# Kernel tuning notes

Measured on AMD Instinct MI355X. Metric: run time of the kernel, lower is better.

Reference implementation:

```python
import math
import jax, jax.numpy as jnp
from jax import lax
import numpy as np

D_MODEL = 2048
BATCH = 1
SEQ = 16384
DEPTH = 2

CHUNK = 64
SSM_WIDTH = D_MODEL // 2
SSM_GROUP = 16
SSM_GROUPS = SSM_WIDTH // SSM_GROUP
SSM_STATE = 64
SSM_DT_MIN = 0.001
SSM_DT_MAX = 0.1
GDN_HEADS = 8
GDN_DK = 128
GDN_DV = 128
GDN_KDIM = GDN_HEADS * GDN_DK
GDN_VDIM = GDN_HEADS * GDN_DV
GDN_CONV_CH = 2 * GDN_KDIM + GDN_VDIM
CONV_WIDTH = 4
GDN_DT_MIN = 0.001
GDN_DT_MAX = 0.1
GDN_A_MAX = 16.0
FFN_HIDDEN = -(-8 * D_MODEL // (3 * 256)) * 256
IN_SIZES = (SSM_WIDTH, GDN_KDIM, GDN_KDIM, GDN_VDIM, GDN_VDIM, GDN_HEADS, GDN_HEADS, D_MODEL, D_MODEL)
PROJ_IN = sum(IN_SIZES)
DEEPNORM_ALPHA = (2 * DEPTH) ** 0.25
DEEPNORM_BETA = (8 * DEPTH) ** -0.25
LN_EPS = 1e-5
NORM_EPS = 1e-6


def layer_norm(x, gain=None, bias=None):
    xf = x.astype(jnp.float32)
    mu = xf.mean(-1, keepdims=True)
    var = jnp.square(xf - mu).mean(-1, keepdims=True)
    y = (xf - mu) * lax.rsqrt(var + LN_EPS)
    if gain is not None:
        y = y * gain.astype(jnp.float32) + bias.astype(jnp.float32)
    return y.astype(x.dtype)


def causal_dwconv(x, w):
    k = w.shape[0]
    xp = jnp.pad(x, ((0, 0), (k - 1, 0), (0, 0)))
    return lax.conv_general_dilated(xp, w.astype(x.dtype)[:, None, :], window_strides=(1,), padding='VALID',
                                    dimension_numbers=('NWC', 'WIO', 'NWC'), feature_group_count=x.shape[-1])


def s5_mixer(u, lam_re, lam_im, log_dt, b_re, b_im, c_re, c_im, d_skip, w_glu, b_glu):
    f32 = jnp.float32
    bsz, seq, _ = u.shape
    uf = u.astype(f32).reshape(bsz, seq, SSM_GROUPS, SSM_GROUP)
    lr, li = lam_re.astype(f32), lam_im.astype(f32)
    dt = jnp.exp(log_dt.astype(f32))[:, None]
    mag = jnp.exp(lr * dt)
    ang = li * dt
    ab_re, ab_im = mag * jnp.cos(ang), mag * jnp.sin(ang)
    den = lr * lr + li * li
    nr, ni = ab_re - 1.0, ab_im
    f_re = (nr * lr + ni * li) / den
    f_im = (ni * lr - nr * li) / den
    br, bi = b_re.astype(f32), b_im.astype(f32)
    bb_re = f_re[..., None] * br - f_im[..., None] * bi
    bb_im = f_re[..., None] * bi + f_im[..., None] * br
    bu_re = jnp.einsum('blgh,gph->blgp', uf, bb_re)
    bu_im = jnp.einsum('blgh,gph->blgp', uf, bb_im)
    a_re = jnp.broadcast_to(ab_re, bu_re.shape)
    a_im = jnp.broadcast_to(ab_im, bu_im.shape)

    def combine(e1, e2):
        a1r, a1i, b1r, b1i = e1
        a2r, a2i, b2r, b2i = e2
        return (a2r * a1r - a2i * a1i, a2r * a1i + a2i * a1r,
                a2r * b1r - a2i * b1i + b2r, a2r * b1i + a2i * b1r + b2i)

    _, _, xs_re, xs_im = lax.associative_scan(combine, (a_re, a_im, bu_re, bu_im), axis=1)
    y = (jnp.einsum('blgp,ghp->blgh', xs_re, c_re.astype(f32))
         - jnp.einsum('blgp,ghp->blgh', xs_im, c_im.astype(f32)))
    y = y.reshape(bsz, seq, SSM_WIDTH) + d_skip.astype(f32) * uf.reshape(bsz, seq, SSM_WIDTH)
    z = jax.nn.gelu(y)
    y = z * jax.nn.sigmoid(z @ w_glu.astype(f32) + b_glu.astype(f32))
    return y.astype(u.dtype)


def chunk_gated_delta_rule(q, k, v, beta, g):
    bsz, seq, nh, dk = q.shape
    dv = v.shape[-1]
    nc = seq // CHUNK

    def to_chunks(t):
        return t.reshape(bsz, nc, CHUNK, nh, -1).transpose(0, 3, 1, 2, 4)

    q, k, v = to_chunks(q), to_chunks(k), to_chunks(v)
    beta = beta.reshape(bsz, nc, CHUNK, nh).transpose(0, 3, 1, 2)
    g_cum = jnp.cumsum(g.reshape(bsz, nc, CHUNK, nh).transpose(0, 3, 1, 2), axis=-1)
    causal = jnp.tril(jnp.ones((CHUNK, CHUNK), dtype=bool))
    strict = jnp.tril(jnp.ones((CHUNK, CHUNK), dtype=bool), k=-1)
    diff = g_cum[..., :, None] - g_cum[..., None, :]
    decay = jnp.exp(jnp.where(causal, diff, -jnp.inf))
    k_beta = k * beta[..., None]
    m = jnp.where(strict, jnp.einsum('bhnid,bhnjd->bhnij', k_beta, k) * decay, 0.0)
    eye = jnp.eye(CHUNK, dtype=jnp.float32)
    t_inv = lax.linalg.triangular_solve(eye + m, jnp.broadcast_to(eye, m.shape), left_side=True,
                                        lower=True, unit_diagonal=True)
    u = jnp.einsum('bhnij,bhnjd->bhnid', t_inv, v * beta[..., None])
    w = jnp.einsum('bhnij,bhnjd->bhnid', t_inv, k_beta * jnp.exp(g_cum)[..., None])
    attn = jnp.einsum('bhnid,bhnjd->bhnij', q, k) * decay
    q_dec = q * jnp.exp(g_cum)[..., None]
    k_tail = k * jnp.exp(g_cum[..., -1:] - g_cum)[..., None]
    g_last = jnp.exp(g_cum[..., -1])

    def step(state, xs):
        u_c, w_c, attn_c, qd_c, kt_c, gl_c = xs
        v_new = u_c - jnp.einsum('bhcd,bhde->bhce', w_c, state)
        o_c = jnp.einsum('bhcd,bhde->bhce', qd_c, state) + jnp.einsum('bhij,bhje->bhie', attn_c, v_new)
        state = state * gl_c[..., None, None] + jnp.einsum('bhcd,bhce->bhde', kt_c, v_new)
        return state, o_c

    xs = tuple(jnp.moveaxis(t, 2, 0) for t in (u, w, attn, q_dec, k_tail, g_last))
    s0 = jnp.zeros((bsz, nh, dk, dv), jnp.float32)
    _, o = lax.scan(step, s0, xs)
    return o.transpose(1, 0, 3, 2, 4).reshape(bsz, seq, nh, dv)


def gated_deltanet(q, k, v, z, beta_logit, a_logit, conv_w, a_log, dt_bias, norm_w):
    f32 = jnp.float32
    bsz, seq, _ = q.shape
    qkv = jax.nn.silu(causal_dwconv(jnp.concatenate([q, k, v], axis=-1), conv_w)).astype(f32)
    q, k, v = jnp.split(qkv, [GDN_KDIM, 2 * GDN_KDIM], axis=-1)
    q = q.reshape(bsz, seq, GDN_HEADS, GDN_DK)
    k = k.reshape(bsz, seq, GDN_HEADS, GDN_DK)
    v = v.reshape(bsz, seq, GDN_HEADS, GDN_DV)
    q = q * lax.rsqrt(jnp.sum(q * q, -1, keepdims=True) + NORM_EPS) * (GDN_DK ** -0.5)
    k = k * lax.rsqrt(jnp.sum(k * k, -1, keepdims=True) + NORM_EPS)
    beta = jax.nn.sigmoid(beta_logit.astype(f32))
    g = -jnp.exp(a_log.astype(f32)) * jax.nn.softplus(a_logit.astype(f32) + dt_bias.astype(f32))
    o = chunk_gated_delta_rule(q, k, v, beta, g)
    o = o * lax.rsqrt(jnp.mean(o * o, -1, keepdims=True) + NORM_EPS) * norm_w.astype(f32)
    o = o * jax.nn.silu(z.astype(f32).reshape(bsz, seq, GDN_HEADS, GDN_DV))
    return o.reshape(bsz, seq, GDN_VDIM).astype(z.dtype)


def hybrid_mixer(h, w_in, lam_re, lam_im, log_dt, b_re, b_im, c_re, c_im, d_skip, w_glu, b_glu,
                 conv_w, a_log, dt_bias, norm_w, w_up_ssm, w_up_gdn, w_out):
    splits = np.cumsum(IN_SIZES)[:-1].tolist()
    u, q, k, v, z, beta_l, a_l, gate_s, gate_g = jnp.split(h @ w_in, splits, axis=-1)
    y_s = s5_mixer(u, lam_re, lam_im, log_dt, b_re, b_im, c_re, c_im, d_skip, w_glu, b_glu) @ w_up_ssm
    y_g = gated_deltanet(q, k, v, z, beta_l, a_l, conv_w, a_log, dt_bias, norm_w) @ w_up_gdn
    merged = jax.nn.sigmoid(gate_s) * y_s + jax.nn.sigmoid(gate_g) * y_g
    return merged @ w_out


def swiglu(h, w_in, w_out):
    gate, up = jnp.split(h @ w_in, 2, axis=-1)
    return (jax.nn.silu(gate) * up) @ w_out


def setup_inputs(seed: int = 0) -> dict:
    key = jax.random.key(seed)
    keys = iter(jax.random.split(key, 40))
    f32 = jnp.float32
    nl = DEPTH

    def normal(shape, scale):
        return scale * jax.random.normal(next(keys), shape, f32)

    def uniform(shape, lo, hi):
        return jax.random.uniform(next(keys), shape, f32, lo, hi)

    x = normal((BATCH, SEQ, D_MODEL), 1.0)
    c = normal((BATCH, D_MODEL), 1.0)
    w_ada = normal((nl, D_MODEL, 6 * D_MODEL), D_MODEL ** -0.5)
    b_ada = normal((nl, 6 * D_MODEL), 0.02)
    w_in = normal((nl, D_MODEL, PROJ_IN), D_MODEL ** -0.5)
    n_idx = jnp.arange(SSM_STATE, dtype=f32)
    ssm_lam_re = -0.5 + normal((nl, SSM_GROUPS, SSM_STATE), 0.01)
    ssm_lam_im = math.pi * n_idx + normal((nl, SSM_GROUPS, SSM_STATE), 0.01)
    ssm_log_dt = uniform((nl, SSM_GROUPS), math.log(SSM_DT_MIN), math.log(SSM_DT_MAX))
    ssm_b_re = normal((nl, SSM_GROUPS, SSM_STATE, SSM_GROUP), (2 * SSM_GROUP) ** -0.5)
    ssm_b_im = normal((nl, SSM_GROUPS, SSM_STATE, SSM_GROUP), (2 * SSM_GROUP) ** -0.5)
    ssm_c_re = normal((nl, SSM_GROUPS, SSM_GROUP, SSM_STATE), SSM_STATE ** -0.5)
    ssm_c_im = normal((nl, SSM_GROUPS, SSM_GROUP, SSM_STATE), SSM_STATE ** -0.5)
    ssm_d = normal((nl, SSM_WIDTH), 1.0)
    ssm_w_glu = normal((nl, SSM_WIDTH, SSM_WIDTH), SSM_WIDTH ** -0.5)
    ssm_b_glu = normal((nl, SSM_WIDTH), 0.02)
    gdn_conv_w = normal((nl, CONV_WIDTH, GDN_CONV_CH), CONV_WIDTH ** -0.5)
    gdn_a_log = jnp.log(uniform((nl, GDN_HEADS), 1.0, GDN_A_MAX))
    dt = jnp.exp(uniform((nl, GDN_HEADS), math.log(GDN_DT_MIN), math.log(GDN_DT_MAX)))
    gdn_dt_bias = dt + jnp.log(-jnp.expm1(-dt))
    gdn_norm_w = 1.0 + normal((nl, GDN_DV), 0.02)
    w_up_ssm = normal((nl, SSM_WIDTH, D_MODEL), SSM_WIDTH ** -0.5)
    w_up_gdn = normal((nl, GDN_VDIM, D_MODEL), GDN_VDIM ** -0.5)
    w_mix_out = normal((nl, D_MODEL, D_MODEL), DEEPNORM_BETA * D_MODEL ** -0.5)
    ln1_g = 1.0 + normal((nl, D_MODEL), 0.02)
    ln1_b = normal((nl, D_MODEL), 0.02)
    ffn_w_in = normal((nl, D_MODEL, 2 * FFN_HIDDEN), D_MODEL ** -0.5)
    ffn_w_out = normal((nl, FFN_HIDDEN, D_MODEL), DEEPNORM_BETA * FFN_HIDDEN ** -0.5)
    ln2_g = 1.0 + normal((nl, D_MODEL), 0.02)
    ln2_b = normal((nl, D_MODEL), 0.02)
    return {'x': x, 'c': c, 'w_ada': w_ada, 'b_ada': b_ada, 'w_in': w_in,
            'ssm_lam_re': ssm_lam_re, 'ssm_lam_im': ssm_lam_im, 'ssm_log_dt': ssm_log_dt,
            'ssm_b_re': ssm_b_re, 'ssm_b_im': ssm_b_im, 'ssm_c_re': ssm_c_re, 'ssm_c_im': ssm_c_im,
            'ssm_d': ssm_d, 'ssm_w_glu': ssm_w_glu, 'ssm_b_glu': ssm_b_glu,
            'gdn_conv_w': gdn_conv_w, 'gdn_a_log': gdn_a_log, 'gdn_dt_bias': gdn_dt_bias, 'gdn_norm_w': gdn_norm_w,
            'w_up_ssm': w_up_ssm, 'w_up_gdn': w_up_gdn, 'w_mix_out': w_mix_out,
            'ln1_g': ln1_g, 'ln1_b': ln1_b, 'ffn_w_in': ffn_w_in, 'ffn_w_out': ffn_w_out,
            'ln2_g': ln2_g, 'ln2_b': ln2_b}


def reference(x, c, w_ada, b_ada, w_in, ssm_lam_re, ssm_lam_im, ssm_log_dt, ssm_b_re, ssm_b_im,
              ssm_c_re, ssm_c_im, ssm_d, ssm_w_glu, ssm_b_glu, gdn_conv_w, gdn_a_log, gdn_dt_bias,
              gdn_norm_w, w_up_ssm, w_up_gdn, w_mix_out, ln1_g, ln1_b, ffn_w_in, ffn_w_out, ln2_g, ln2_b):
    for l in range(DEPTH):
        mod = (jax.nn.silu(c) @ w_ada[l] + b_ada[l])[:, None, :]
# ... rest of the reference not shown
```

## Files before the change

### kernel.hip

```cpp
#include <hip/hip_runtime.h>
#include <hip/hip_cooperative_groups.h>
#include <cstdio>
namespace cg = cooperative_groups;

#define LAS __attribute__((address_space(3)))
#define DI __device__ __forceinline__
typedef unsigned short bf16_t;
typedef short bf16x8 __attribute__((ext_vector_type(8)));
typedef float f32x2 __attribute__((ext_vector_type(2)));
typedef float f32x4 __attribute__((ext_vector_type(4)));
typedef float f32x16 __attribute__((ext_vector_type(16)));
typedef unsigned u32x4 __attribute__((ext_vector_type(4)));
typedef unsigned u32x2 __attribute__((ext_vector_type(2)));
typedef __bf16 bf2_t __attribute__((ext_vector_type(2)));

constexpr int L = 16384, DM = 2048, NPROJ = 9472, FH = 5632, NTHR = 512;
constexpr float ALPHA = 1.41421356237f;
constexpr int LDS_BYTES = 143360;

constexpr size_t SZ_WIN = (size_t)NPROJ * DM * 2, SZ_WGLU = 1024ull * 1024 * 2, SZ_WUP = 2048ull * 1024 * 2, SZ_WOUT = 2048ull * 2048 * 2,
                 SZ_WF1 = 11264ull * 2048 * 2, SZ_WF2 = 2048ull * 5632 * 2;
constexpr size_t O_WIN = 0, O_WGLU = O_WIN + SZ_WIN, O_WUPS = O_WGLU + SZ_WGLU, O_WUPG = O_WUPS + SZ_WUP, O_WOUT = O_WUPG + SZ_WUP,
                 O_WF1 = O_WOUT + SZ_WOUT, O_WF2 = O_WF1 + SZ_WF1;
constexpr size_t SZ_BT2 = 64ull * 512 * 640 * 2, SZ_M2 = 64ull * 256 * 512 * 2;
// ... 2 lines not shown
constexpr size_t O_A = O_M2 + SZ_M2;
constexpr size_t FRAG_ITEM = 57344, UFR_ITEM = 32768;
constexpr size_t O_UFR = O_A + 2048 * FRAG_ITEM;
constexpr size_t O_Y2 = O_A, O_T1 = O_A + (size_t)L * 1024 * 2, O_MRG = O_T1 + (size_t)L * 2048 * 2;
constexpr size_t SZ_B = (size_t)L * DM * 4;
constexpr size_t O_B = O_A + SZ_A, O_QKV = O_B, O_Z = O_B + (size_t)L * 3072 * 2;
constexpr size_t O_C = O_B + SZ_B, O_SGS = O_C, O_SGG = O_C + (size_t)L * 2048 * 2;
constexpr size_t O_D = O_C + 2 * (size_t)L * 2048 * 2;
constexpr size_t O_ZS = O_D, O_OBF = O_D + (size_t)L * 1024 * 2;
constexpr size_t O_E = O_D + (size_t)L * 2048 * 2;
constexpr size_t O_LOG = O_E + 64ull * 512 * 640 * 2;
constexpr size_t O_XEND = O_LOG + (size_t)L * 16 * 4;
constexpr size_t O_MOD = O_XEND + 64ull * 512 * 128 * 4;
constexpr size_t O_A32 = O_MOD + 2 * 12288 * 4;
constexpr size_t O_GL = O_A32 + 64 * 64 * 2 * 4;
constexpr size_t WS_END = O_GL + 8 * 256 * 4;

struct Params {
    const float* in[28];
    float* out;
    unsigned char* ws;
};

extern "C" __device__ size_t __ockl_get_num_groups(unsigned);
typedef const __attribute__((address_space(4))) Params* PP;
DI int TID() { int t = __builtin_amdgcn_workitem_id_x(); asm volatile("" : "+v"(t)); return t; }
DI int GDIM() { return (int)__ockl_get_num_groups(0); }
DI int BID() { int t = __builtin_amdgcn_workgroup_id_x(); asm volatile("" : "+s"(t)); return t; }
DI unsigned pk2(float lo, float hi) { f32x2 v = {lo, hi}; bf2_t b = __builtin_convertvector(v, bf2_t); return __builtin_bit_cast(unsigned, b); }
DI bf16_t f2bf(float f) { return (bf16_t)(pk2(f, 0.f) & 0xffffu); }
DI float bflo(unsigned w) { return __uint_as_float(w << 16); }
DI float bfhi(unsigned w) { return __uint_as_float(w & 0xffff0000u); }
DI void unpack8(u32x4 w, float* f) { f[0] = bflo(w.x); f[1] = bfhi(w.x); f[2] = bflo(w.y); f[3] = bfhi(w.y); f[4] = bflo(w.z); f[5] = bfhi(w.z); f[6] = bflo(w.w); f[7] = bfhi(w.w); }
DI u32x4 pack8(const float* f) { u32x4 w; w.x = pk2(f[0], f[1]); w.y = pk2(f[2], f[3]); w.z = pk2(f[4], f[5]); w.w = pk2(f[6], f[7]); return w; }
DI u32x4 pack44(f32x4 a, f32x4 b) { u32x4 w; w.x = pk2(a[0], a[1]); w.y = pk2(a[2], a[3]); w.z = pk2(b[0], b[1]); w.w = pk2(b[2], b[3]); return w; }
DI float sigmoidf_(float x) { return 1.f / (1.f + __expf(-x)); }
DI float siluf_(float x) { return x / (1.f + __expf(-x)); }
DI float gelu_tanh(float y) { float t = 0.7978845608f * (y + 0.044715f * y * y * y); float e = __expf(2.f * t); return 0.5f * y * (2.f - 2.f / (e + 1.f)); }
DI int crow(int reg, int h) { return (reg & 3) + 8 * (reg >> 2) + 4 * h; }
#define MFMA32(a, b, c) __builtin_amdgcn_mfma_f32_32x32x16_bf16((a), (b), (c), 0, 0, 0)

namespace pg8 {
constexpr int BM = 256, BK = 64, HALF = 128, HTB = HALF * BK * 2, STAGE_BYTES = 8 * HTB, NXCD = 8, WGM = 8;
DI int lds_byte(int r, int c) { const int st = (r >> 4) * 2 + (c >> 5), rr = r & 15, cc = c & 31, ob = rr * 64 + cc * 2; return st * 1024 + (ob ^ (((ob >> 9) & 1) << 5)); }
DI void stage_rc(int b, int& R, int& C) { const int st = b / 1024, sb = b % 1024, swz = sb ^ (((sb >> 9) & 1) << 5); R = (st >> 1) * 16 + swz / 64; C = (st & 1) * 32 + (swz % 64) / 2; }
DI int perm32(int rho) { const int n = rho >> 4, i = rho & 15; return 8 * (i >> 2) + 4 * n + (i & 3); }
struct Unit { int pm, pn; };
struct Gemm { const bf16_t* A; const bf16_t* Bt; int lda, ldb, K; };

struct StaticOrder {
    int nM, nN, nwg, G, c;
    DI void init(int M, int N, int G_, int c_) { nM = M / BM; nN = N / BM; nwg = nM * nN; G = G_; c = c_; }
    DI bool next(int i, Unit& u) const {
// ... 207 lines not shown

template <int MODE> DI int rowmap(int n) {
    if (MODE == 1) return n < 5120 ? n : (n < 5136 ? 9216 + (n - 5120) : n - 16);
    if (MODE == 2) { if (n < 5632) return (n >> 7) * 256 + (n & 127); const int m = n - 5632; return (m >> 7) * 256 + 128 + (m & 127); }
    return n;
}
template <int MODE> DI void transpose_job(LAS unsigned char* lds, const float* src, int K, int N, bf16_t* dst) {
    LAS float* tl = (LAS float*)lds;
    const int tid = TID(), tn = (N + 63) >> 6, tk = K >> 6, ntile = tn * tk;
    for (int t = BID(); t < ntile; t += GDIM()) {
        const int k0 = (t / tn) * 64, n0 = (t % tn) * 64;
#pragma unroll
        for (int i = 0; i < 2; ++i) { const int kk = (tid >> 4) + 32 * i, nn = (tid & 15) * 4;
            f32x4 v = {0.f, 0.f, 0.f, 0.f}; if (n0 + nn < N) v = *(const f32x4*)(src + (size_t)(k0 + kk) * N + n0 + nn);
            tl[kk * 65 + nn] = v[0]; tl[kk * 65 + nn + 1] = v[1]; tl[kk * 65 + nn + 2] = v[2]; tl[kk * 65 + nn + 3] = v[3]; }
        __syncthreads();
        { const int n = tid >> 3, ko = (tid & 7) * 8;
          if (n0 + n < N) { float f[8];
#pragma unroll
              for (int j = 0; j < 8; ++j) f[j] = tl[(ko + j) * 65 + n];
              *(u32x4*)(dst + (size_t)rowmap<MODE>(n0 + n) * K + k0 + ko) = pack8(f); } }
        __syncthreads();
    }
}

DI void phase_weights(LAS unsigned char* lds, PP p, int l) {
    unsigned char* ws = p->ws;
    transpose_job<1>(lds, p->in[4] + (size_t)l * 2048 * 9232, 2048, 9232, (bf16_t*)(ws + O_WIN));
    transpose_job<0>(lds, p->in[13] + (size_t)l * 1024 * 1024, 1024, 1024, (bf16_t*)(ws + O_WGLU));
    transpose_job<0>(lds, p->in[19] + (size_t)l * 1024 * 2048, 1024, 2048, (bf16_t*)(ws + O_WUPS));
    transpose_job<0>(lds, p->in[20] + (size_t)l * 1024 * 2048, 1024, 2048, (bf16_t*)(ws + O_WUPG));
    transpose_job<0>(lds, p->in[21] + (size_t)l * 2048 * 2048, 2048, 2048, (bf16_t*)(ws + O_WOUT));
    transpose_job<2>(lds, p->in[24] + (size_t)l * 2048 * 11264, 2048, 11264, (bf16_t*)(ws + O_WF1));
    transpose_job<0>(lds, p->in[25] + (size_t)l * 5632 * 2048, 5632, 2048, (bf16_t*)(ws + O_WF2));
    { u32x4* z = (u32x4*)(ws + O_WIN + (size_t)9232 * 2048 * 2); const int nz = 240 * 2048 * 2 / 16;
      for (int i = BID() * NTHR + TID(); i < nz; i += GDIM() * NTHR) z[i] = (u32x4){0u, 0u, 0u, 0u}; }
}
// ... 95 lines not shown
#pragma unroll
            for (int i = 0; i < 4; ++i) for (int k = 0; k < 8; ++k) s += v[i][k];
            const float mu = wave_sum(s) * (1.f / DM); float q = 0.f;
#pragma unroll
            for (int i = 0; i < 4; ++i) for (int k = 0; k < 8; ++k) { const float d = v[i][k] - mu; q += d * d; }
            const float rs = rsqrtf(wave_sum(q) * (1.f / DM) + 1e-5f);
#pragma unroll
            for (int i = 0; i < 4; ++i) { const int c0 = i * 512 + lane * 8; float f[8];
                const f32x4 s0 = *(const f32x4*)(sc + c0), s1 = *(const f32x4*)(sc + c0 + 4), h0 = *(const f32x4*)(sh + c0), h1 = *(const f32x4*)(sh + c0 + 4);
                for (int k = 0; k < 4; ++k) { f[k] = (v[i][k] - mu) * rs * (1.f + s0[k]) + h0[k]; f[4 + k] = (v[i][4 + k] - mu) * rs * (1.f + s1[k]) + h1[k]; }
                *(u32x4*)(dsth + (size_t)row * DM + c0) = pack8(f); }
        }
    }
}

DI void phase_carry(PP p) {
    const int id = BID() * NTHR + TID();
    if (id >= 4096) return;
    const int g = id >> 6, pp = id & 63;
    const float* a32 = (const float*)(p->ws + O_A32); const float* xe = (const float*)(p->ws + O_XEND) + (size_t)g * 512 * 128 + pp;
    bf16_t* up = (bf16_t*)(p->ws + O_E) + (size_t)g * 512 * 640 + 512 + pp;
    const float ar = a32[id * 2], ai = a32[id * 2 + 1];
    float xr = 0.f, xi = 0.f;
#pragma unroll 8
    for (int c = 0; c < 512; ++c) {
        up[(size_t)c * 640] = f2bf(xr); up[(size_t)c * 640 + 64] = f2bf(xi);
        const float er = xe[(size_t)c * 128], ei = xe[(size_t)c * 128 + 64];
        const float nr = ar * xr - ai * xi + er, ni = ar * xi + ai * xr + ei; xr = nr; xi = ni;
    }
}

constexpr int QN_O = 0, KN_O = 17408, XTK_O = 34816, XTV_O = 53248, KT2_O = 71680, TIMG_O = 90112, MM_O = 99328, AT_O = 116736, SC_O = 134144;
DI void gdn_intra(LAS unsigned char* lds, PP p, int l, int item) {
    { unsigned lb = (unsigned)(size_t)lds; asm volatile("" : "+v"(lb)); lds = (LAS unsigned char*)lb; }
    const int tid = TID(), w = tid >> 6, lane = tid & 63, r = lane & 31, h = lane >> 5;
    const int hd = item >> 8, n = item & 255, tok0 = n * 64;
    LAS bf16_t* Qn = (LAS bf16_t*)(lds + QN_O); LAS bf16_t* Kn = (LAS bf16_t*)(lds + KN_O);
    LAS bf16_t* XTk = (LAS bf16_t*)(lds + XTK_O); LAS bf16_t* XTv = (LAS bf16_t*)(lds + XTV_O); LAS bf16_t* KT2 = (LAS bf16_t*)(lds + KT2_O);
    LAS bf16_t* Timg = (LAS bf16_t*)(lds + TIMG_O); LAS float* Mm = (LAS float*)(lds + MM_O); LAS float* At = (LAS float*)(lds + AT_O);
    LAS float* scb = (LAS float*)(lds + SC_O); LAS float* scg = scb + 64; LAS float* sce = scb + 128; LAS float* scl = scb + 192;
    const float* logit = (const float*)(p->ws + O_LOG);
    const bf16_t* qkv = (const bf16_t*)(p->ws + O_QKV);
    unsigned char* fb = p->ws + O_A + (size_t)item * FRAG_ITEM;
    unsigned char* ub = p->ws + O_UFR + (size_t)item * UFR_ITEM;
    if (tid < 64) {
        const int tok = tok0 + tid;
        const float bl = logit[(size_t)tok * 16 + hd], al = logit[(size_t)tok * 16 + 8 + hd];
        const float beta = 1.f / (1.f + expf(-bl));
        const float xx = al + p->in[17][l * 8 + hd];
        const float sp = xx > 20.f ? xx : log1pf(expf(xx));
        float gc = -expf(p->in[16][l * 8 + hd]) * sp;
#pragma unroll
        for (int off = 1; off < 64; off <<= 1) { const float t = __shfl_up(gc, off); if (tid >= off) gc += t; }
        const float gl = __shfl(gc, 63);
        scb[tid] = beta; scg[tid] = gc; sce[tid] = expf(gc); scl[tid] = expf(gl - gc);
        if (tid == 0) ((float*)(p->ws + O_GL))[hd * 256 + n] = expf(gl);
    }
    __syncthreads();
    const float* cw = p->in[15] + (size_t)l * 4 * 3072;
#pragma unroll 1
    for (int mat = 0; mat < 3; ++mat) {
#pragma unroll 1
        for (int it = 0; it < 2; ++it) {
            const int id = tid + NTHR * it, j = id >> 4, o = id & 15, col = mat * 1024 + hd * 128 + o * 8;
            float a[8];
#pragma unroll
            for (int i = 0; i < 8; ++i) a[i] = 0.f;
#pragma unroll
            for (int kk = 0; kk < 4; ++kk) { const int t = tok0 + j - 3 + kk;
                if (t >= 0) { float x[8]; unpack8(*(const u32x4*)(qkv + (size_t)t * 3072 + col), x);
                    const f32x4 w0 = *(const f32x4*)(cw + kk * 3072 + col), w1 = *(const f32x4*)(cw + kk * 3072 + col + 4);
                    for (int i = 0; i < 4; ++i) { a[i] += w0[i] * x[i]; a[4 + i] += w1[i] * x[4 + i]; } } }
#pragma unroll
            for (int i = 0; i < 8; ++i) a[i] = a[i] / (1.f + expf(-a[i]));
            if (mat < 2) {
                float ss = 0.f;
#pragma unroll
                for (int i = 0; i < 8; ++i) ss += a[i] * a[i];
                ss += __shfl_xor(ss, 1); ss += __shfl_xor(ss, 2); ss += __shfl_xor(ss, 4); ss += __shfl_xor(ss, 8);
                const float sc = rsqrtf(ss + 1e-6f) * (mat == 0 ? 0.08838834764831845f : 1.f);
#pragma unroll
                for (int i = 0; i < 8; ++i) a[i] *= sc;
            }
            if (mat == 0) {
                *(LAS u32x4*)(Qn + j * 136 + o * 8) = pack8(a);
                const float eg = sce[j]; const int ct = j >> 5, s = o >> 1, part = o & 1;
                unsigned char* q0 = fb + 16384 + ((size_t)((ct * 8 + s) * 64 + (j & 31))) * 16 + 8 * part;
                u32x2 lo, hi2; lo.x = pk2(a[0] * eg, a[1] * eg); lo.y = pk2(a[2] * eg, a[3] * eg); hi2.x = pk2(a[4] * eg, a[5] * eg); hi2.y = pk2(a[6] * eg, a[7] * eg);
                *(u32x2*)q0 = lo; *(u32x2*)(q0 + 32 * 16) = hi2;
            } else if (mat == 1) {
                *(LAS u32x4*)(Kn + j * 136 + o * 8) = pack8(a);
                const float f1 = scb[j] * sce[j], f2 = scl[j];
#pragma unroll
                for (int i = 0; i < 8; ++i) { XTk[(o * 8 + i) * 72 + j] = f2bf(a[i] * f1); KT2[(o * 8 + i) * 72 + j] = f2bf(a[i] * f2); }
            } else {
                const float f1 = scb[j];
#pragma unroll
                for (int i = 0; i < 8; ++i) XTv[(o * 8 + i) * 72 + j] = f2bf(a[i] * f1);
            }
        }
    }
    __syncthreads();
    {
        const int isq = w >> 2, it = (w & 3) >> 1, jt = w & 1;
        LAS bf16_t* Ai = isq ? Qn : Kn;
        f32x16 acc; for (int i = 0; i < 16; ++i) acc[i] = 0.f;
#pragma unroll
        for (int s = 0; s < 8; ++s) { const bf16x8 a = *(const LAS bf16x8*)(Ai + (32 * it + r) * 136 + 16 * s + 8 * h), b = *(const LAS bf16x8*)(Kn + (32 * jt + r) * 136 + 16 * s + 8 * h);
            acc = MFMA32(a, b, acc); }
        const int col = 32 * jt + r; const float gcc = scg[col];
#pragma unroll
        for (int i = 0; i < 16; ++i) { const int row = 32 * it + crow(i, h);
            if (isq) At[row * 68 + col] = (row >= col) ? acc[i] * expf(scg[row] - gcc) : 0.f;
            else Mm[row * 68 + col] = (row > col) ? scb[row] * acc[i] * expf(scg[row] - gcc) : 0.f; }
    }
    __syncthreads();
    if (w == 0) {
        float t[64]; const float lanef = (float)lane;
#pragma unroll
        for (int i = 0; i < 64; ++i) {
            float a0 = fmaxf(0.f, 1.f - fabsf(lanef - (float)i)), a1 = 0.f;
#pragma unroll
            for (int j4 = 0; j4 < (i + 3) / 4; ++j4) { const f32x4 mv = *(const LAS f32x4*)(Mm + i * 68 + j4 * 4);
#pragma unroll
                for (int jj = 0; jj < 4; ++jj) { const int j = j4 * 4 + jj; if (j < i) { if (jj & 1) a1 -= mv[jj] * t[j]; else a0 -= mv[jj] * t[j]; } } }
            t[i] = a0 + a1;
            if ((i & 3) == 3) asm volatile("" ::: "memory");
        }
#pragma unroll
        for (int i = 0; i < 64; ++i) Timg[i * 72 + lane] = f2bf(t[i]);
    } else {
        for (int id = tid - 64; id < 1536; id += 448) {
            const int ln = id & 63, rr = ln & 31, hh = ln >> 5;
            if (id < 1024) { const int f = id >> 6, dt = f >> 2, s = f & 3; const int d = 32 * dt + rr;
                const u32x2 lo = *(const LAS u32x2*)(KT2 + d * 72 + 16 * s + 4 * hh), hi2 = *(const LAS u32x2*)(KT2 + d * 72 + 16 * s + 8 + 4 * hh);
                *(u32x4*)(fb + 40960 + (size_t)(f * 64 + ln) * 16) = (u32x4){lo.x, lo.y, hi2.x, hi2.y};
            } else { const int f = (id - 1024) >> 6, ct = f >> 2, s = f & 3; const int row = 32 * ct + rr;
                const f32x4 lo = *(const LAS f32x4*)(At + row * 68 + 16 * s + 4 * hh), hi2 = *(const LAS f32x4*)(At + row * 68 + 16 * s + 8 + 4 * hh);
                *(u32x4*)(fb + 32768 + (size_t)(f * 64 + ln) * 16) = pack44(lo, hi2); }
        }
    }
    __syncthreads();
    {
        const int ct = w >> 2, et = w & 3;
        f32x16 acc; for (int i = 0; i < 16; ++i) acc[i] = 0.f;
#pragma unroll
        for (int s = 0; s < 4; ++s) { const bf16x8 a = *(const LAS bf16x8*)(Timg + (32 * ct + r) * 72 + 16 * s + 8 * h), b = *(const LAS bf16x8*)(XTv + (32 * et + r) * 72 + 16 * s + 8 * h);
            acc = MFMA32(a, b, acc); }
        float* ud = (float*)(ub + (size_t)(ct * 4 + et) * 4096 + lane * 64);
#pragma unroll
        for (int q = 0; q < 4; ++q) *(f32x4*)(ud + 4 * q) = (f32x4){acc[4 * q], acc[4 * q + 1], acc[4 * q + 2], acc[4 * q + 3]};
        const int dt = w >> 1, c2 = w & 1;
        f32x16 ac2; for (int i = 0; i < 16; ++i) ac2[i] = 0.f;
#pragma unroll
        for (int s = 0; s < 4; ++s) { const bf16x8 a = *(const LAS bf16x8*)(XTk + (32 * dt + r) * 72 + 16 * s + 8 * h), b = *(const LAS bf16x8*)(Timg + (32 * c2 + r) * 72 + 16 * s + 8 * h);
            ac2 = MFMA32(a, b, ac2); }
#pragma unroll
        for (int sp = 0; sp < 2; ++sp) { u32x4 wv; wv.x = pk2(ac2[8 * sp], ac2[8 * sp + 1]); wv.y = pk2(ac2[8 * sp + 2], ac2[8 * sp + 3]); wv.z = pk2(ac2[8 * sp + 4], ac2[8 * sp + 5]); wv.w = pk2(ac2[8 * sp + 6], ac2[8 * sp + 7]);
            *(u32x4*)(fb + (size_t)((c2 * 8 + 2 * dt + sp) * 64 + lane) * 16) = wv; }
    }
    __syncthreads();
}

DI void gdn_scan(LAS unsigned char* lds, PP p, int wg) {
    const int tid = TID(), w = tid >> 6, lane = tid & 63, r = lane & 31, h = lane >> 5;
    const int hd = wg >> 1, cb = wg & 1, rt = w >> 1, et = w & 1;
    LAS u32x4* Simg = (LAS u32x4*)lds;
    LAS u32x4* Vimg = (LAS u32x4*)(lds + 16384);
    f32x16 S; for (int i = 0; i < 16; ++i) S[i] = 0.f;
    Simg[((2 * rt) * 2 + et) * 64 + lane] = (u32x4){0u, 0u, 0u, 0u}; Simg[((2 * rt + 1) * 2 + et) * 64 + lane] = (u32x4){0u, 0u, 0u, 0u};
    __syncthreads();
    const unsigned char* fb = p->ws + O_A + (size_t)(hd * 256) * FRAG_ITEM;
    const unsigned char* ub = p->ws + O_UFR + (size_t)(hd * 256) * UFR_ITEM;
    const float* GL = (const float*)(p->ws + O_GL) + hd * 256;
    bf16_t* obf = (bf16_t*)(p->ws + O_OBF);
    const size_t a1off = (rt < 2 ? 0 : 16384) + (size_t)((rt & 1) * 8) * 1024 + lane * 16;
    const size_t ktoff = 40960 + (size_t)(rt * 4) * 1024 + lane * 16;
    const size_t atoff = 32768 + (size_t)((rt & 1) * 4) * 1024 + lane * 16;
    const size_t uoff = (size_t)((rt & 1) * 4 + 2 * cb + et) * 4096 + lane * 64;
    bf16x8 A1[8], KT[4], AT[4]; f32x4 U[4];
    for (int s = 0; s < 4; ++s) { AT[s] = (bf16x8){0,0,0,0,0,0,0,0}; U[s] = (f32x4){0.f,0.f,0.f,0.f}; }
#define SCAN_LOAD(A1_, KT_, AT_, U_, n_) do { const unsigned char* f_ = fb + (size_t)(n_) * FRAG_ITEM; \
        _Pragma("unroll") for (int s = 0; s < 8; ++s) A1_[s] = *(const bf16x8*)(f_ + a1off + s * 1024); \
        _Pragma("unroll") for (int s = 0; s < 4; ++s) KT_[s] = *(const bf16x8*)(f_ + ktoff + s * 1024); \
        if (rt >= 2) { _Pragma("unroll") for (int s = 0; s < 4; ++s) AT_[s] = *(const bf16x8*)(f_ + atoff + s * 1024); } \
        else { const float* u_ = (const float*)(ub + (size_t)(n_) * UFR_ITEM + uoff); _Pragma("unroll") for (int q = 0; q < 4; ++q) U_[q] = *(const f32x4*)(u_ + 4 * q); } } while (0)
    SCAN_LOAD(A1, KT, AT, U, 0);
    for (int n = 0; n < 256; ++n) {
        bf16x8 A1n[8], KTn[4], ATn[4]; f32x4 Un[4];
        for (int s = 0; s < 4; ++s) { ATn[s] = (bf16x8){0,0,0,0,0,0,0,0}; Un[s] = (f32x4){0.f,0.f,0.f,0.f}; }
        const int nn = n + 1 < 256 ? n + 1 : n;
        SCAN_LOAD(A1n, KTn, ATn, Un, nn);
        const float gl = GL[n];
        f32x16 acc; for (int i = 0; i < 16; ++i) acc[i] = 0.f;
#pragma unroll
        for (int s = 0; s < 8; ++s) { const bf16x8 b = __builtin_bit_cast(bf16x8, Simg[(s * 2 + et) * 64 + lane]); acc = MFMA32(A1[s], b, acc); }
        if (rt < 2) {
#pragma unroll
            for (int sp = 0; sp < 2; ++sp) { float v[8];
#pragma unroll
                for (int j = 0; j < 8; ++j) v[j] = U[(8 * sp + j) >> 2][(8 * sp + j) & 3] - acc[8 * sp + j];
                Vimg[((2 * rt + sp) * 2 + et) * 64 + lane] = pack8(v); }
        }
        __syncthreads();
#pragma unroll
        for (int i = 0; i < 16; ++i) S[i] *= gl;
#pragma unroll
        for (int s = 0; s < 4; ++s) { const bf16x8 b = __builtin_bit_cast(bf16x8, Vimg[(s * 2 + et) * 64 + lane]); S = MFMA32(KT[s], b, S); if (rt >= 2) acc = MFMA32(AT[s], b, acc); }
        if (rt >= 2) {
            const int col = hd * 128 + 64 * cb + 32 * et + r;
#pragma unroll
            for (int i = 0; i < 16; ++i) { const int tok = 64 * n + 32 * (rt - 2) + crow(i, h); obf[(size_t)tok * 1024 + col] = f2bf(acc[i]); }
        }
#pragma unroll
        for (int sp = 0; sp < 2; ++sp) { float v[8];
#pragma unroll
            for (int j = 0; j < 8; ++j) v[j] = S[8 * sp + j];
            Simg[((2 * rt + sp) * 2 + et) * 64 + lane] = pack8(v); }
        __syncthreads();
#pragma unroll
        for (int s = 0; s < 8; ++s) A1[s] = A1n[s];
#pragma unroll
        for (int s = 0; s < 4; ++s) { KT[s] = KTn[s]; AT[s] = ATn[s]; U[s] = Un[s]; }
    }
#undef SCAN_LOAD
}

DI void phase_normgate(PP p, int l, int nblk, int bid) {
    bf16_t* obf = (bf16_t*)(p->ws + O_OBF); const bf16_t* z = (const bf16_t*)(p->ws + O_Z);
    const int o8 = TID() & 15;
    const f32x4 w0 = *(const f32x4*)(p->in[18] + l * 128 + o8 * 8), w1 = *(const f32x4*)(p->in[18] + l * 128 + o8 * 8 + 4);
    for (int grp = bid * 32 + (TID() >> 4); grp < L * 8; grp += nblk * 32) {
        const size_t base = (size_t)(grp >> 3) * 1024 + (grp & 7) * 128 + o8 * 8;
        float o[8], zz[8]; unpack8(*(const u32x4*)(obf + base), o); unpack8(*(const u32x4*)(z + base), zz);
        float ss = 0.f;
#pragma unroll
        for (int i = 0; i < 8; ++i) ss += o[i] * o[i];
        ss += __shfl_xor(ss, 1); ss += __shfl_xor(ss, 2); ss += __shfl_xor(ss, 4); ss += __shfl_xor(ss, 8);
        const float sc = rsqrtf(ss * (1.f / 128.f) + 1e-6f);
#pragma unroll
// ... 19 lines not shown
        bf16_t* hbuf = (bf16_t*)(ws + O_D);
        float* vbuf = (float*)(ws + O_B);
        const float* ml = mod + l * 12288;
        switch (ph) {
        case 0:
            phase_mod(lds, p); phase_weights(lds, p, 0); phase_s5pre(lds, p, 0);
            break;
        case 1:
            phase_ln<false, true>(p->in[0], nullptr, nullptr, nullptr, mod + 0, mod + 2048, hbuf);
            break;
        case 2: {
            Gemm g{hbuf, (const bf16_t*)(ws + O_WIN), DM, DM, DM}; StaticOrder S; S.init(L, NPROJ, G, bid);
            EpiProj E{(bf16_t*)(ws + O_E), (bf16_t*)(ws + O_QKV), (bf16_t*)(ws + O_Z), (bf16_t*)(ws + O_SGS), (bf16_t*)(ws + O_SGG), (float*)(ws + O_LOG)};
            gemm_phase(lds, g, S, E); } break;
        case 3: {
            { Gemm g{(const bf16_t*)(ws + O_E), (const bf16_t*)(ws + O_M2), 640, 512, 512}; OrderS5X S{G, bid}; EpiXend E{(float*)(ws + O_XEND)};
              gemm_phase(lds, g, S, E); }
            __syncthreads();
            for (int item = bid; item < 2048; item += G) gdn_intra(lds, p, l, item); } break;
        case 4:
            phase_carry(p);
            break;
        case 5:
            if (bid < 16) gdn_scan(lds, p, bid);
            else { Gemm g{(const bf16_t*)(ws + O_E), (const bf16_t*)(ws + O_BT2), 640, 640, 640}; OrderS5Y S{G - 16, bid - 16};
                   EpiS5Y E{(const bf16_t*)(ws + O_E), p->in[12] + l * 1024, (bf16_t*)(ws + O_ZS)}; gemm_phase(lds, g, S, E); }
            break;
        case 6: {
            phase_normgate(p, l, G, bid);
            Gemm g{(const bf16_t*)(ws + O_ZS), (const bf16_t*)(ws + O_WGLU), 1024, 1024, 1024}; StaticOrder S; S.init(L, 1024, G, bid);
            EpiGlu E{(const bf16_t*)(ws + O_ZS), p->in[14] + l * 1024, (bf16_t*)(ws + O_Y2)}; gemm_phase(lds, g, S, E); } break;
        case 7: {
            Gemm g{(const bf16_t*)(ws + O_Y2), (const bf16_t*)(ws + O_WUPS), 1024, 1024, 1024}; StaticOrder S; S.init(L, 2048, G, bid);
            EpiUp<0> E{(const bf16_t*)(ws + O_SGS), nullptr, (bf16_t*)(ws + O_T1)}; gemm_phase(lds, g, S, E); } break;
        case 8: {
            Gemm g{(const bf16_t*)(ws + O_OBF), (const bf16_t*)(ws + O_WUPG), 1024, 1024, 1024}; StaticOrder S; S.init(L, 2048, G, bid);
// ... 10 lines not shown
            EpiSwiglu E{(bf16_t*)(ws + O_A)}; gemm_phase(lds, g, S, E); } break;
        case 12: {
            Gemm g{(const bf16_t*)(ws + O_A), (const bf16_t*)(ws + O_WF2), FH, FH, FH}; StaticOrder S; S.init(L, DM, G, bid);
            EpiResid E{vbuf, ml + 10240, vbuf}; gemm_phase(lds, g, S, E); } break;
        default:
            if (l == 0) {
                phase_ln<true, true>(vbuf, p->in[26], p->in[27], p->out, mod + 12288, mod + 12288 + 2048, hbuf);
                __syncthreads();
                phase_weights(lds, p, 1);
                phase_s5pre(lds, p, 1);
            } else {
                phase_ln<true, false>(vbuf, p->in[26] + DM, p->in[27] + DM, p->out, nullptr, nullptr, nullptr);
            }
            break;
        }
        if (st != 25) grid.sync();
    }
}

extern "C" void kernel_launch(void* const* d_in, const int* in_sizes, int n_in, void* d_out, int out_size, void* d_ws, size_t ws_size, hipStream_t stream) {
    static int grid_blocks = 0;
    if (grid_blocks == 0) {
        if (n_in != 28 || ws_size < WS_END) { fprintf(stderr, "kernel_launch: need 28 inputs and %zu bytes of workspace; got %d, %zu\n", (size_t)WS_END, n_in, ws_size); grid_blocks = -1; return; }
        int dev = 0, cus = 0, per_cu = 0;
        hipGetDevice(&dev);
        hipDeviceGetAttribute(&cus, hipDeviceAttributeMultiprocessorCount, dev);
        if (hipFuncSetAttribute((const void*)hybrid_fwd, hipFuncAttributeMaxDynamicSharedMemorySize, LDS_BYTES) != hipSuccess) { fprintf(stderr, "kernel_launch: hipFuncSetAttribute failed\n"); grid_blocks = -1; return; }
        hipOccupancyMaxActiveBlocksPerMultiprocessor(&per_cu, (const void*)hybrid_fwd, NTHR, LDS_BYTES);
        if (per_cu < 1) { fprintf(stderr, "kernel_launch: occupancy query says %d blocks per CU\n", per_cu); per_cu = 1; }
        (void)hipGetLastError();
        grid_blocks = cus;
    }
    if (grid_blocks < 0) return;
    Params p{};
    for (int i = 0; i < 28; ++i) p.in[i] = (const float*)d_in[i];
    p.out = (float*)d_out; p.ws = (unsigned char*)d_ws;
    void* args[] = {&p};
    hipError_t e = hipLaunchCooperativeKernel((const void*)hybrid_fwd, dim3(grid_blocks), dim3(NTHR), args, LDS_BYTES, stream);
    if (e != hipSuccess) fprintf(stderr, "cooperative launch failed: %s (grid %d)\n", hipGetErrorString(e), grid_blocks);
}
```

Before: 7.964 ms.

## Replace grid.sync with custom atomic barrier, overlap carry with GDN intra, pipeline scan

Replaces cooperative-groups grid.sync with a hand-rolled monotonic atomic counter barrier, with the counter zeroed by a memset before each launch. Workgroup syncs become lighter LDS-only barriers that wait only on lgkmcnt. GDN intra-chunk work moves from stage 3 into stage 4, where it runs alongside the S5 carry scan on the remaining blocks. The GDN scan is restructured into a two-deep software-pipelined load, and accurate exp/log calls switch to fast intrinsics with a polynomial softplus for small inputs. This risks memory-ordering bugs in the custom barrier and small accuracy loss from the fast math.

```diff
diff --git a/kernel.hip b/kernel.hip
--- a/kernel.hip
+++ b/kernel.hip
@@ -40,7 +40,8 @@
 constexpr size_t O_MOD = O_XEND + 64ull * 512 * 128 * 4;
 constexpr size_t O_A32 = O_MOD + 2 * 12288 * 4;
 constexpr size_t O_GL = O_A32 + 64 * 64 * 2 * 4;
-constexpr size_t WS_END = O_GL + 8 * 256 * 4;
+constexpr size_t O_BAR = O_GL + 8 * 256 * 4;
+constexpr size_t WS_END = O_BAR + 256;
 
 struct Params {
     const float* in[28];
@@ -63,6 +64,21 @@
 DI float sigmoidf_(float x) { return 1.f / (1.f + __expf(-x)); }
 DI float siluf_(float x) { return x / (1.f + __expf(-x)); }
 DI float gelu_tanh(float y) { float t = 0.7978845608f * (y + 0.044715f * y * y * y); float e = __expf(2.f * t); return 0.5f * y * (2.f - 2.f / (e + 1.f)); }
+DI void lds_barrier() { asm volatile("s_waitcnt lgkmcnt(0)" ::: "memory"); __builtin_amdgcn_s_barrier(); asm volatile("" ::: "memory"); }
+DI void gbar(unsigned* cnt, unsigned target) {
+    asm volatile("s_waitcnt vmcnt(0) lgkmcnt(0)" ::: "memory");
+    __builtin_amdgcn_s_barrier();
+    if (__builtin_amdgcn_workitem_id_x() == 0) {
+        __builtin_amdgcn_fence(__ATOMIC_RELEASE, "agent");
+        asm volatile("s_waitcnt vmcnt(0) lgkmcnt(0)" ::: "memory");
+        __hip_atomic_fetch_add(cnt, 1u, __ATOMIC_RELAXED, __HIP_MEMORY_SCOPE_AGENT);
+        while (__hip_atomic_load(cnt, __ATOMIC_RELAXED, __HIP_MEMORY_SCOPE_AGENT) < target) __builtin_amdgcn_s_sleep(2);
+    }
+    asm volatile("" ::: "memory");
+    __builtin_amdgcn_s_barrier();
+    __builtin_amdgcn_fence(__ATOMIC_ACQUIRE, "agent");
+    asm volatile("s_waitcnt vmcnt(0)" ::: "memory");
+}
 DI int crow(int reg, int h) { return (reg & 3) + 8 * (reg >> 2) + 4 * h; }
 #define MFMA32(a, b, c) __builtin_amdgcn_mfma_f32_32x32x16_bf16((a), (b), (c), 0, 0, 0)
 
@@ -300,13 +316,13 @@
         for (int i = 0; i < 2; ++i) { const int kk = (tid >> 4) + 32 * i, nn = (tid & 15) * 4;
             f32x4 v = {0.f, 0.f, 0.f, 0.f}; if (n0 + nn < N) v = *(const f32x4*)(src + (size_t)(k0 + kk) * N + n0 + nn);
             tl[kk * 65 + nn] = v[0]; tl[kk * 65 + nn + 1] = v[1]; tl[kk * 65 + nn + 2] = v[2]; tl[kk * 65 + nn + 3] = v[3]; }
-        __syncthreads();
+        lds_barrier();
         { const int n = tid >> 3, ko = (tid & 7) * 8;
           if (n0 + n < N) { float f[8];
 #pragma unroll
               for (int j = 0; j < 8; ++j) f[j] = tl[(ko + j) * 65 + n];
               *(u32x4*)(dst + (size_t)rowmap<MODE>(n0 + n) * K + k0 + ko) = pack8(f); } }
-        __syncthreads();
+        lds_barrier();
     }
 }
 
@@ -432,15 +448,15 @@
     }
 }
 
-DI void phase_carry(PP p) {
-    const int id = BID() * NTHR + TID();
+DI void phase_carry(PP p, int bid) {
+    const int id = bid * NTHR + TID();
     if (id >= 4096) return;
     const int g = id >> 6, pp = id & 63;
     const float* a32 = (const float*)(p->ws + O_A32); const float* xe = (const float*)(p->ws + O_XEND) + (size_t)g * 512 * 128 + pp;
     bf16_t* up = (bf16_t*)(p->ws + O_E) + (size_t)g * 512 * 640 + 512 + pp;
     const float ar = a32[id * 2], ai = a32[id * 2 + 1];
     float xr = 0.f, xi = 0.f;
-#pragma unroll 8
+#pragma unroll 32
     for (int c = 0; c < 512; ++c) {
         up[(size_t)c * 640] = f2bf(xr); up[(size_t)c * 640 + 64] = f2bf(xi);
         const float er = xe[(size_t)c * 128], ei = xe[(size_t)c * 128 + 64];
@@ -464,17 +480,18 @@
     if (tid < 64) {
         const int tok = tok0 + tid;
         const float bl = logit[(size_t)tok * 16 + hd], al = logit[(size_t)tok * 16 + 8 + hd];
-        const float beta = 1.f / (1.f + expf(-bl));
+        const float beta = 1.f / (1.f + __expf(-bl));
         const float xx = al + p->in[17][l * 8 + hd];
-        const float sp = xx > 20.f ? xx : log1pf(expf(xx));
-        float gc = -expf(p->in[16][l * 8 + hd]) * sp;
+        const float ex = __expf(fminf(xx, 20.f));
+        const float sp = xx > 20.f ? xx : (ex < 0.05f ? ex * (1.f - ex * (0.5f - ex * (0.33333333f - ex * 0.25f))) : __logf(1.f + ex));
+        float gc = -__expf(p->in[16][l * 8 + hd]) * sp;
 #pragma unroll
         for (int off = 1; off < 64; off <<= 1) { const float t = __shfl_up(gc, off); if (tid >= off) gc += t; }
         const float gl = __shfl(gc, 63);
-        scb[tid] = beta; scg[tid] = gc; sce[tid] = expf(gc); scl[tid] = expf(gl - gc);
-        if (tid == 0) ((float*)(p->ws + O_GL))[hd * 256 + n] = expf(gl);
-    }
-    __syncthreads();
+        scb[tid] = beta; scg[tid] = gc; sce[tid] = __expf(gc); scl[tid] = __expf(gl - gc);
+        if (tid == 0) ((float*)(p->ws + O_GL))[hd * 256 + n] = __expf(gl);
+    }
+    lds_barrier();
     const float* cw = p->in[15] + (size_t)l * 4 * 3072;
 #pragma unroll 1
     for (int mat = 0; mat < 3; ++mat) {
@@ -490,7 +507,7 @@
                     const f32x4 w0 = *(const f32x4*)(cw + kk * 3072 + col), w1 = *(const f32x4*)(cw + kk * 3072 + col + 4);
                     for (int i = 0; i < 4; ++i) { a[i] += w0[i] * x[i]; a[4 + i] += w1[i] * x[4 + i]; } } }
 #pragma unroll
-            for (int i = 0; i < 8; ++i) a[i] = a[i] / (1.f + expf(-a[i]));
+            for (int i = 0; i < 8; ++i) a[i] = a[i] / (1.f + __expf(-a[i]));
             if (mat < 2) {
                 float ss = 0.f;
 #pragma unroll
@@ -518,7 +535,7 @@
             }
         }
     }
-    __syncthreads();
+    lds_barrier();
     {
         const int isq = w >> 2, it = (w & 3) >> 1, jt = w & 1;
         LAS bf16_t* Ai = isq ? Qn : Kn;
@@ -529,10 +546,10 @@
         const int col = 32 * jt + r; const float gcc = scg[col];
 #pragma unroll
         for (int i = 0; i < 16; ++i) { const int row = 32 * it + crow(i, h);
-            if (isq) At[row * 68 + col] = (row >= col) ? acc[i] * expf(scg[row] - gcc) : 0.f;
-            else Mm[row * 68 + col] = (row > col) ? scb[row] * acc[i] * expf(scg[row] - gcc) : 0.f; }
-    }
-    __syncthreads();
+            if (isq) At[row * 68 + col] = (row >= col) ? acc[i] * __expf(scg[row] - gcc) : 0.f;
+            else Mm[row * 68 + col] = (row > col) ? scb[row] * acc[i] * __expf(scg[row] - gcc) : 0.f; }
+    }
+    lds_barrier();
     if (w == 0) {
         float t[64]; const float lanef = (float)lane;
 #pragma unroll
@@ -558,7 +575,7 @@
                 *(u32x4*)(fb + 32768 + (size_t)(f * 64 + ln) * 16) = pack44(lo, hi2); }
         }
     }
-    __syncthreads();
+    lds_barrier();
     {
         const int ct = w >> 2, et = w & 3;
         f32x16 acc; for (int i = 0; i < 16; ++i) acc[i] = 0.f;
@@ -577,7 +594,7 @@
         for (int sp = 0; sp < 2; ++sp) { u32x4 wv; wv.x = pk2(ac2[8 * sp], ac2[8 * sp + 1]); wv.y = pk2(ac2[8 * sp + 2], ac2[8 * sp + 3]); wv.z = pk2(ac2[8 * sp + 4], ac2[8 * sp + 5]); wv.w = pk2(ac2[8 * sp + 6], ac2[8 * sp + 7]);
             *(u32x4*)(fb + (size_t)((c2 * 8 + 2 * dt + sp) * 64 + lane) * 16) = wv; }
     }
-    __syncthreads();
+    lds_barrier();
 }
 
 DI void gdn_scan(LAS unsigned char* lds, PP p, int wg) {
@@ -587,61 +604,48 @@
     LAS u32x4* Vimg = (LAS u32x4*)(lds + 16384);
     f32x16 S; for (int i = 0; i < 16; ++i) S[i] = 0.f;
     Simg[((2 * rt) * 2 + et) * 64 + lane] = (u32x4){0u, 0u, 0u, 0u}; Simg[((2 * rt + 1) * 2 + et) * 64 + lane] = (u32x4){0u, 0u, 0u, 0u};
-    __syncthreads();
+    lds_barrier();
     const unsigned char* fb = p->ws + O_A + (size_t)(hd * 256) * FRAG_ITEM;
     const unsigned char* ub = p->ws + O_UFR + (size_t)(hd * 256) * UFR_ITEM;
     const float* GL = (const float*)(p->ws + O_GL) + hd * 256;
     bf16_t* obf = (bf16_t*)(p->ws + O_OBF);
     const size_t a1off = (rt < 2 ? 0 : 16384) + (size_t)((rt & 1) * 8) * 1024 + lane * 16;
     const size_t ktoff = 40960 + (size_t)(rt * 4) * 1024 + lane * 16;
-    const size_t atoff = 32768 + (size_t)((rt & 1) * 4) * 1024 + lane * 16;
-    const size_t uoff = (size_t)((rt & 1) * 4 + 2 * cb + et) * 4096 + lane * 64;
-    bf16x8 A1[8], KT[4], AT[4]; f32x4 U[4];
-    for (int s = 0; s < 4; ++s) { AT[s] = (bf16x8){0,0,0,0,0,0,0,0}; U[s] = (f32x4){0.f,0.f,0.f,0.f}; }
-#define SCAN_LOAD(A1_, KT_, AT_, U_, n_) do { const unsigned char* f_ = fb + (size_t)(n_) * FRAG_ITEM; \
-        _Pragma("unroll") for (int s = 0; s < 8; ++s) A1_[s] = *(const bf16x8*)(f_ + a1off + s * 1024); \
-        _Pragma("unroll") for (int s = 0; s < 4; ++s) KT_[s] = *(const bf16x8*)(f_ + ktoff + s * 1024); \
-        if (rt >= 2) { _Pragma("unroll") for (int s = 0; s < 4; ++s) AT_[s] = *(const bf16x8*)(f_ + atoff + s * 1024); } \
-        else { const float* u_ = (const float*)(ub + (size_t)(n_) * UFR_ITEM + uoff); _Pragma("unroll") for (int q = 0; q < 4; ++q) U_[q] = *(const f32x4*)(u_ + 4 * q); } } while (0)
-    SCAN_LOAD(A1, KT, AT, U, 0);
-    for (int n = 0; n < 256; ++n) {
-        bf16x8 A1n[8], KTn[4], ATn[4]; f32x4 Un[4];
-        for (int s = 0; s < 4; ++s) { ATn[s] = (bf16x8){0,0,0,0,0,0,0,0}; Un[s] = (f32x4){0.f,0.f,0.f,0.f}; }
-        const int nn = n + 1 < 256 ? n + 1 : n;
-        SCAN_LOAD(A1n, KTn, ATn, Un, nn);
-        const float gl = GL[n];
-        f32x16 acc; for (int i = 0; i < 16; ++i) acc[i] = 0.f;
-#pragma unroll
-        for (int s = 0; s < 8; ++s) { const bf16x8 b = __builtin_bit_cast(bf16x8, Simg[(s * 2 + et) * 64 + lane]); acc = MFMA32(A1[s], b, acc); }
-        if (rt < 2) {
-#pragma unroll
-            for (int sp = 0; sp < 2; ++sp) { float v[8];
-#pragma unroll
-                for (int j = 0; j < 8; ++j) v[j] = U[(8 * sp + j) >> 2][(8 * sp + j) & 3] - acc[8 * sp + j];
-                Vimg[((2 * rt + sp) * 2 + et) * 64 + lane] = pack8(v); }
-        }
-        __syncthreads();
-#pragma unroll
-        for (int i = 0; i < 16; ++i) S[i] *= gl;
-#pragma unroll
-        for (int s = 0; s < 4; ++s) { const bf16x8 b = __builtin_bit_cast(bf16x8, Vimg[(s * 2 + et) * 64 + lane]); S = MFMA32(KT[s], b, S); if (rt >= 2) acc = MFMA32(AT[s], b, acc); }
-        if (rt >= 2) {
-            const int col = hd * 128 + 64 * cb + 32 * et + r;
-#pragma unroll
-            for (int i = 0; i < 16; ++i) { const int tok = 64 * n + 32 * (rt - 2) + crow(i, h); obf[(size_t)tok * 1024 + col] = f2bf(acc[i]); }
-        }
-#pragma unroll
-        for (int sp = 0; sp < 2; ++sp) { float v[8];
-#pragma unroll
-            for (int j = 0; j < 8; ++j) v[j] = S[8 * sp + j];
-            Simg[((2 * rt + sp) * 2 + et) * 64 + lane] = pack8(v); }
-        __syncthreads();
-#pragma unroll
-        for (int s = 0; s < 8; ++s) A1[s] = A1n[s];
-#pragma unroll
-        for (int s = 0; s < 4; ++s) { KT[s] = KTn[s]; AT[s] = ATn[s]; U[s] = Un[s]; }
-    }
-#undef SCAN_LOAD
+    const unsigned char* xbase = rt >= 2 ? fb + 32768 + (size_t)((rt & 1) * 4) * 1024 + lane * 16 : ub + (size_t)((rt & 1) * 4 + 2 * cb + et) * 4096 + lane * 64;
+    const size_t xitem = rt >= 2 ? FRAG_ITEM : UFR_ITEM, xstep = rt >= 2 ? 1024 : 16;
+#define SCAN_LOAD_A1(A1_, n_) do { const unsigned char* f_ = fb + (size_t)(n_) * FRAG_ITEM + a1off; \
+        _Pragma("unroll") for (int s = 0; s < 8; ++s) A1_[s] = *(const bf16x8*)(f_ + s * 1024); } while (0)
+#define SCAN_LOAD_X(KT_, X_, n_) do { const unsigned char* f_ = fb + (size_t)(n_) * FRAG_ITEM + ktoff; const unsigned char* x_ = xbase + (size_t)(n_) * xitem; \
+        _Pragma("unroll") for (int s = 0; s < 4; ++s) { KT_[s] = *(const bf16x8*)(f_ + s * 1024); X_[s] = *(const u32x4*)(x_ + s * xstep); } } while (0)
+#define SCAN_STEP(n_, A1_, KT_, X_) do { \
+        const float gl = GL[n_]; const int n2_ = (n_) + 2 < 256 ? (n_) + 2 : 255; \
+        f32x16 acc; for (int i = 0; i < 16; ++i) acc[i] = 0.f; \
+        _Pragma("unroll") for (int s = 0; s < 8; ++s) { const bf16x8 b = __builtin_bit_cast(bf16x8, Simg[(s * 2 + et) * 64 + lane]); acc = MFMA32(A1_[s], b, acc); } \
+        SCAN_LOAD_A1(A1_, n2_); \
+        if (rt < 2) { \
+            _Pragma("unroll") for (int sp = 0; sp < 2; ++sp) { float v[8]; \
+                _Pragma("unroll") for (int j = 0; j < 8; ++j) v[j] = __builtin_bit_cast(f32x4, X_[(8 * sp + j) >> 2])[(8 * sp + j) & 3] - acc[8 * sp + j]; \
+                Vimg[((2 * rt + sp) * 2 + et) * 64 + lane] = pack8(v); } } \
+        lds_barrier(); \
+        _Pragma("unroll") for (int i = 0; i < 16; ++i) S[i] *= gl; \
+        _Pragma("unroll") for (int s = 0; s < 4; ++s) { const bf16x8 b = __builtin_bit_cast(bf16x8, Vimg[(s * 2 + et) * 64 + lane]); S = MFMA32(KT_[s], b, S); \
+            if (rt >= 2) acc = MFMA32(__builtin_bit_cast(bf16x8, X_[s]), b, acc); } \
+        SCAN_LOAD_X(KT_, X_, n2_); \
+        if (rt >= 2) { const int col = hd * 128 + 64 * cb + 32 * et + r; \
+            _Pragma("unroll") for (int i = 0; i < 16; ++i) { const int tok = 64 * (n_) + 32 * (rt - 2) + crow(i, h); obf[(size_t)tok * 1024 + col] = f2bf(acc[i]); } } \
+        _Pragma("unroll") for (int sp = 0; sp < 2; ++sp) { float v[8]; \
+            _Pragma("unroll") for (int j = 0; j < 8; ++j) v[j] = S[8 * sp + j]; \
+            Simg[((2 * rt + sp) * 2 + et) * 64 + lane] = pack8(v); } \
+        lds_barrier(); } while (0)
+    bf16x8 A1a[8], A1b[8], KTa[4], KTb[4]; u32x4 Xa[4], Xb[4];
+    SCAN_LOAD_A1(A1a, 0); SCAN_LOAD_X(KTa, Xa, 0); SCAN_LOAD_A1(A1b, 1); SCAN_LOAD_X(KTb, Xb, 1);
+    for (int n = 0; n < 256; n += 2) {
+        SCAN_STEP(n, A1a, KTa, Xa);
+        SCAN_STEP(n + 1, A1b, KTb, Xb);
+    }
+#undef SCAN_LOAD_A1
+#undef SCAN_LOAD_X
+#undef SCAN_STEP
 }
 
 DI void phase_normgate(PP p, int l, int nblk, int bid) {
@@ -691,12 +695,11 @@
             EpiProj E{(bf16_t*)(ws + O_E), (bf16_t*)(ws + O_QKV), (bf16_t*)(ws + O_Z), (bf16_t*)(ws + O_SGS), (bf16_t*)(ws + O_SGG), (float*)(ws + O_LOG)};
             gemm_phase(lds, g, S, E); } break;
         case 3: {
-            { Gemm g{(const bf16_t*)(ws + O_E), (const bf16_t*)(ws + O_M2), 640, 512, 512}; OrderS5X S{G, bid}; EpiXend E{(float*)(ws + O_XEND)};
-              gemm_phase(lds, g, S, E); }
-            __syncthreads();
-            for (int item = bid; item < 2048; item += G) gdn_intra(lds, p, l, item); } break;
+            Gemm g{(const bf16_t*)(ws + O_E), (const bf16_t*)(ws + O_M2), 640, 512, 512}; OrderS5X S{G, bid}; EpiXend E{(float*)(ws + O_XEND)};
+            gemm_phase(lds, g, S, E); } break;
         case 4:
-            phase_carry(p);
+            if (bid < 8) phase_carry(p, bid);
+            else { for (int item = bid - 8; item < 2048; item += G - 8) gdn_intra(lds, p, l, item); }
             break;
         case 5:
             if (bid < 16) gdn_scan(lds, p, bid);
@@ -737,7 +740,8 @@
             }
             break;
         }
-        if (st != 25) grid.sync();
+        if (st == 0) grid.sync();
+        else if (st != 25) gbar((unsigned*)(ws + O_BAR), (unsigned)(st * G));
     }
 }
 
@@ -758,6 +762,7 @@
     Params p{};
     for (int i = 0; i < 28; ++i) p.in[i] = (const float*)d_in[i];
     p.out = (float*)d_out; p.ws = (unsigned char*)d_ws;
+    if (hipMemsetAsync((char*)d_ws + O_BAR, 0, 256, stream) != hipSuccess) { fprintf(stderr, "kernel_launch: hipMemsetAsync failed\n"); return; }
     void* args[] = {&p};
     hipError_t e = hipLaunchCooperativeKernel((const void*)hybrid_fwd, dim3(grid_blocks), dim3(NTHR), args, LDS_BYTES, stream);
     if (e != hipSuccess) fprintf(stderr, "cooperative launch failed: %s (grid %d)\n", hipGetErrorString(e), grid_blocks);
```

Result: faster. 7.330 ms (-8.0%).
